# Kernel tuning notes

Hardware: AMD Instinct MI355X
Metric: run time of the kernel (lower is better)

The kernel has to match this reference:

```python
"""Hybrid decoder block with parallel head groups (Hymba-style).

One combined input projection feeds two token mixers side by side:
  * group A: QK-normed NoPE dilated sliding-window attention (LongNet mixture of
    (window, dilation) = (128,1), (512,4), (2048,16), merged per query by softmax denominators),
  * group B: mLSTM matrix memory (xLSTM) in chunkwise-parallel stabilised form, with a causal
    depthwise short convolution on q/k, per-head RMSNorm and a sigmoid output gate.
Group outputs are concatenated and mapped by one output projection, then a pre-RMSNorm SwiGLU FFN.

Inputs: x (BATCH, SEQ, D_MODEL) float32 plus per-layer parameters (leading DEPTH axis).
Output: (BATCH, SEQ, D_MODEL).
"""
import jax, jax.numpy as jnp
from jax import lax

D_MODEL = 2048
BATCH = 4
SEQ = 4096
DEPTH = 1

HEAD_DIM = 128
ATTN_HEADS = 8
MLSTM_HEADS = 8
ATTN_WIDTH = ATTN_HEADS * HEAD_DIM
MLSTM_WIDTH = MLSTM_HEADS * HEAD_DIM
MIX_WIDTH = ATTN_WIDTH + MLSTM_WIDTH
ATTN_PATTERNS = ((128, 1), (512, 4), (2048, 16))
ATTN_BLOCK = 128
MLSTM_CHUNK = 128
CONV_WIDTH = 4
FFN_HIDDEN = ((8 * D_MODEL + 3 * 256 - 1) // (3 * 256)) * 256
IN_WIDTH = 3 * ATTN_WIDTH + 4 * MLSTM_WIDTH + 2 * MLSTM_HEADS
EPS = 1e-6
MASK_VALUE = -1e30
M_INIT = -1e30


def rmsnorm(x, g):
    x32 = x.astype(jnp.float32)
    y = x32 * lax.rsqrt(jnp.mean(x32 * x32, axis=-1, keepdims=True) + EPS)
    return (y * g.astype(jnp.float32)).astype(x.dtype)


def causal_depthwise_conv(u, w, b):
    c = u.shape[-1]
    y = lax.conv_general_dilated(u, w[:, None, :].astype(u.dtype), window_strides=(1,),
                                 padding=[(CONV_WIDTH - 1, 0)],
                                 dimension_numbers=("NWC", "WIO", "NWC"),
                                 feature_group_count=c)
    return y + b.astype(u.dtype)


def strided_window_attention(q, k, v, span, dil):
    """Causal attention of each query t to keys t - j*dil, j = 0..span.
    Keys are gathered by stride: the sequence is split into its dil residue classes
    (t = i*dil + r); inside each class the pattern is a plain causal window of span steps,
    computed over banded blocks (current + previous block of ATTN_BLOCK steps).
    q, k, v: (B, S, H, Dh). Returns normalised output (B, S, H, Dh) f32 and log-denominator (B, S, H)."""
    assert span <= ATTN_BLOCK
    B, S, H, Dh = q.shape
    n = S // dil
    nb = -(-n // ATTN_BLOCK)
    n_pad = nb * ATTN_BLOCK

    def to_blocks(t):
        t = t.reshape(B, n, dil, H, Dh)
        t = jnp.pad(t, ((0, 0), (0, n_pad - n), (0, 0), (0, 0), (0, 0)))
        return t.reshape(B, nb, ATTN_BLOCK, dil, H, Dh)

    def with_prev(t):
        prev = jnp.pad(t, ((0, 0), (1, 0), (0, 0), (0, 0), (0, 0), (0, 0)))[:, :-1]
        return jnp.concatenate([prev, t], axis=2)

    qb = to_blocks(q)
    kw = with_prev(to_blocks(k))
    vw = with_prev(to_blocks(v))
    scores = jnp.einsum("bnqrhd,bnkrhd->bnrhqk", qb, kw).astype(jnp.float32)
    q_idx = jnp.arange(ATTN_BLOCK)[:, None]
    k_idx = jnp.arange(2 * ATTN_BLOCK)[None, :] - ATTN_BLOCK
    dist = q_idx - k_idx
    blk = jnp.arange(nb)[:, None, None]
    valid = (dist >= 0) & (dist <= span) & (blk * ATTN_BLOCK + k_idx >= 0)
    scores = jnp.where(valid[None, :, None, None], scores, MASK_VALUE)
    m = jnp.max(scores, axis=-1, keepdims=True)
    p = jnp.exp(scores - m)
    s = jnp.sum(p, axis=-1, keepdims=True)
    o = jnp.einsum("bnrhqk,bnkrhd->bnqrhd", p / s, vw.astype(jnp.float32))
    lse = (m + jnp.log(s))[..., 0]
    o = o.reshape(B, n_pad, dil, H, Dh)[:, :n].reshape(B, S, H, Dh)
    lse = lse.transpose(0, 1, 4, 2, 3).reshape(B, n_pad, dil, H)[:, :n].reshape(B, S, H)
    return o, lse


def dilated_window_attention(q, k, v):
    outs, lses = [], []
    for window, dil in ATTN_PATTERNS:
        o, lse = strided_window_attention(q, k, v, window // dil, dil)
        outs.append(o)
        lses.append(lse)
    alpha = jax.nn.softmax(jnp.stack(lses, axis=0), axis=0)
    out = jnp.sum(alpha[..., None] * jnp.stack(outs, axis=0), axis=0)
    return out.astype(q.dtype)


def mlstm_chunkwise(q, k, v, i_pre, f_pre):
    """Stabilised mLSTM, chunkwise-parallel. q,k,v: (B, S, H, Dh); i_pre, f_pre: (B, S, H).
    C_t = f_t C_{t-1} + i_t v_t k_t^T, n_t = f_t n_{t-1} + i_t k_t, i_t = exp(i_pre), f_t = sigmoid(f_pre),
    h_t = (C_t q_t) / max(|n_t . q_t|, 1), tracked with stabiliser m_t."""
    B, S, H, Dh = q.shape
    L = MLSTM_CHUNK
    nc = S // L

    def chunks(t):
        return t.astype(jnp.float32).transpose(0, 2, 1, 3).reshape(B, H, nc, L, Dh)

    def gchunks(t):
        return t.astype(jnp.float32).transpose(0, 2, 1).reshape(B, H, nc, L)

    qc, kc, vc = chunks(q), chunks(k) * (Dh ** -0.5), chunks(v)
    ic = gchunks(i_pre)
    b = jnp.cumsum(jax.nn.log_sigmoid(gchunks(f_pre)), axis=-1)

    b_last = b[..., -1]
    a = b_last[..., None] - b + ic
    m_chunk = jnp.max(a, axis=-1)
    wa = jnp.exp(a - m_chunk[..., None])
    kv_chunk = jnp.einsum("bhcl,bhcld,bhcle->bhcde", wa, kc, vc)
    n_chunk = jnp.einsum("bhcl,bhcld->bhcd", wa, kc)

    def step(carry, xs):
        C, nvec, m = carry
        bl, mc, kvc, nch = xs
        m_new = jnp.maximum(bl + m, mc)
        decay = jnp.exp(bl + m - m_new)
        scale = jnp.exp(mc - m_new)
        C_new = decay[..., None, None] * C + scale[..., None, None] * kvc
        n_new = decay[..., None] * nvec + scale[..., None] * nch
        return (C_new, n_new, m_new), (C, nvec, m)

    init = (jnp.zeros((B, H, Dh, Dh), jnp.float32), jnp.zeros((B, H, Dh), jnp.float32),
            jnp.full((B, H), M_INIT, jnp.float32))
    xs = (jnp.moveaxis(b_last, 2, 0), jnp.moveaxis(m_chunk, 2, 0),
          jnp.moveaxis(kv_chunk, 2, 0), jnp.moveaxis(n_chunk, 2, 0))
    _, (C_prev, n_prev, m_prev) = lax.scan(step, init, xs)
    C_prev = jnp.moveaxis(C_prev, 0, 2)
    n_prev = jnp.moveaxis(n_prev, 0, 2)
    m_prev = jnp.moveaxis(m_prev, 0, 2)

    causal = jnp.tril(jnp.ones((L, L), dtype=bool))
    log_d = jnp.where(causal, b[..., :, None] - b[..., None, :] + ic[..., None, :], MASK_VALUE)
    inter = b + m_prev[..., None]
    m_t = jnp.maximum(inter, jnp.max(log_d, axis=-1))
    w = jnp.exp(log_d - m_t[..., None]) * jnp.einsum("bhcld,bhcsd->bhcls", qc, kc)
    g = jnp.exp(inter - m_t)
    num = g[..., None] * jnp.einsum("bhcld,bhcde->bhcle", qc, C_prev) + jnp.einsum("bhcls,bhcse->bhcle", w, vc)
    den = g * jnp.einsum("bhcld,bhcd->bhcl", qc, n_prev) + jnp.sum(w, axis=-1)
    h = num / jnp.maximum(jnp.abs(den), jnp.exp(-m_t))[..., None]
    return h.reshape(B, H, S, Dh).transpose(0, 2, 1, 3).astype(q.dtype)


def setup_inputs(seed: int = 0) -> dict:
    key = jax.random.key(seed)
    ks = jax.random.split(key, 16)

    def normal(k, shape, scale):
        return jax.random.normal(k, shape, jnp.float32) * scale

    x = normal(ks[0], (BATCH, SEQ, D_MODEL), 1.0)
    norm_mix_g = 1.0 + normal(ks[1], (DEPTH, D_MODEL), 0.02)
    w_in = normal(ks[2], (DEPTH, D_MODEL, IN_WIDTH), D_MODEL ** -0.5)
    conv_w = normal(ks[3], (DEPTH, CONV_WIDTH, 2 * MLSTM_WIDTH), CONV_WIDTH ** -0.5)
    conv_b = normal(ks[4], (DEPTH, 2 * MLSTM_WIDTH), 0.02)
    i_bias = normal(ks[5], (DEPTH, MLSTM_HEADS), 0.1)
    f_bias = jnp.linspace(3.0, 6.0, MLSTM_HEADS, dtype=jnp.float32)[None] + normal(ks[6], (DEPTH, MLSTM_HEADS), 0.1)
    gate_b = jnp.concatenate([i_bias, f_bias], axis=-1)
    q_norm_g = 1.0 + normal(ks[7], (DEPTH, HEAD_DIM), 0.02)
    k_norm_g = 1.0 + normal(ks[8], (DEPTH, HEAD_DIM), 0.02)
    mlstm_norm_g = 1.0 + normal(ks[9], (DEPTH, MLSTM_HEADS, HEAD_DIM), 0.02)
    w_out = normal(ks[10], (DEPTH, MIX_WIDTH, D_MODEL), MIX_WIDTH ** -0.5)
    norm_ffn_g = 1.0 + normal(ks[11], (DEPTH, D_MODEL), 0.02)
    w_gate = normal(ks[12], (DEPTH, D_MODEL, FFN_HIDDEN), D_MODEL ** -0.5)
    w_up = normal(ks[13], (DEPTH, D_MODEL, FFN_HIDDEN), D_MODEL ** -0.5)
    w_down = normal(ks[14], (DEPTH, FFN_HIDDEN, D_MODEL), FFN_HIDDEN ** -0.5)
    return {"x": x, "norm_mix_g": norm_mix_g, "w_in": w_in, "conv_w": conv_w, "conv_b": conv_b,
            "gate_b": gate_b, "q_norm_g": q_norm_g, "k_norm_g": k_norm_g, "mlstm_norm_g": mlstm_norm_g,
            "w_out": w_out, "norm_ffn_g": norm_ffn_g, "w_gate": w_gate, "w_up": w_up, "w_down": w_down}


def reference(x, norm_mix_g, w_in, conv_w, conv_b, gate_b, q_norm_g, k_norm_g, mlstm_norm_g,
              w_out, norm_ffn_g, w_gate, w_up, w_down):
    B, S, _ = x.shape
    offsets = [ATTN_WIDTH * i for i in (1, 2, 3)] + [3 * ATTN_WIDTH + MLSTM_WIDTH * i for i in (1, 2, 3, 4)]

    def heads(t, n_heads):
        return t.reshape(B, S, n_heads, HEAD_DIM)

    for layer in range(DEPTH):
        h = rmsnorm(x, norm_mix_g[layer])
        proj = h @ w_in[layer]
        aq, ak, av, mq, mk, mv, mo, gates = jnp.split(proj, offsets, axis=-1)

        aq = rmsnorm(heads(aq, ATTN_HEADS), q_norm_g[layer]) * (HEAD_DIM ** -0.5)
        ak = rmsnorm(heads(ak, ATTN_HEADS), k_norm_g[layer])
        attn_out = dilated_window_attention(aq, ak, heads(av, ATTN_HEADS)).reshape(B, S, ATTN_WIDTH)

        mqk = jax.nn.silu(causal_depthwise_conv(jnp.concatenate([mq, mk], axis=-1), conv_w[layer], conv_b[layer]))
        mq, mk = jnp.split(mqk, 2, axis=-1)
        gates = gates + gate_b[layer]
        cell = mlstm_chunkwise(heads(mq, MLSTM_HEADS), heads(mk, MLSTM_HEADS), heads(mv, MLSTM_HEADS),
                               gates[..., :MLSTM_HEADS], gates[..., MLSTM_HEADS:])
        mlstm_out = jax.nn.sigmoid(mo) * rmsnorm(cell, mlstm_norm_g[layer]).reshape(B, S, MLSTM_WIDTH)

        x = x + jnp.concatenate([attn_out, mlstm_out], axis=-1) @ w_out[layer]

        h = rmsnorm(x, norm_ffn_g[layer])
        x = x + (jax.nn.silu(h @ w_gate[layer]) * (h @ w_up[layer])) @ w_down[layer]
    return x
```

## Files before the change

kernel.hip:

```cpp
#include <hip/hip_runtime.h>
#include <cstdio>
#include <cstdint>
namespace pg8 {
#define PG8_LAS __attribute__((address_space(3)))
typedef unsigned short bf16_t;
typedef short bf16x8 __attribute__((ext_vector_type(8)));
typedef float f32x4 __attribute__((ext_vector_type(4)));
typedef unsigned u32x4 __attribute__((ext_vector_type(4)));
constexpr int BM = 256, BK = 64, HALF = 128, HTB = HALF * BK * 2  , STAGE_BYTES = 8 * HTB, NXCD = 8, WGM = 8;

__host__ __device__ __forceinline__ int lds_byte(int r, int c) { const int st = (r >> 4) * 2 + (c >> 5), rr = r & 15, cc = c & 31, ob = rr * 64 + cc * 2; return st * 1024 + (ob ^ (((ob >> 9) & 1) << 5)); }
__host__ __device__ __forceinline__ void stage_rc(int b, int& R, int& C) { const int st = b / 1024, sb = b % 1024, swz = sb ^ (((sb >> 9) & 1) << 5); R = (st >> 1) * 16 + swz / 64; C = (st & 1) * 32 + (swz % 64) / 2; }
__host__ __device__ __forceinline__ int perm32(int rho) { const int n = rho >> 4, i = rho & 15; return 8 * (i >> 2) + 4 * n + (i & 3); }

struct Unit { int pm, pn; };
struct Gemm { const bf16_t* A; const bf16_t* Bt; int M, N, K; };

struct StaticOrder {
    int nM, nN, nwg, G, c;
    __host__ __device__ void init(int M, int N, int G_, int c_) { nM = M / BM; nN = N / BM; nwg = nM * nN; G = G_; c = c_; }
    __host__ __device__ bool next(int i, Unit& u) const {
        const long L = (long)i * G + c; if (L >= nwg) return false;
        int wgid = (int)L; { const int q = nwg / NXCD, r = nwg % NXCD, xcd = wgid % NXCD, off = wgid / NXCD; wgid = (xcd < r ? xcd * (q + 1) : r * (q + 1) + (xcd - r) * q) + off; }
        const int nig = WGM * nN, gid = wgid / nig, fm = gid * WGM, gsz = (nM - fm) < WGM ? (nM - fm) : WGM;
// ... 432 lines not shown
        while (it < NITEMS) {
            int itn = it + NGW; if (itn < NITEMS) { tb = decode(itn); p0_load(tb, vb, lane); }
            p0_emit(ta, va, scr, lane);
            it = itn; if (it >= NITEMS) break;
            itn = it + NGW; if (itn < NITEMS) { ta = decode(itn); p0_load(ta, va, lane); }
            p0_emit(tb, vb, scr, lane);
            it = itn;
        }
    }
    const float* x = in[0]; const float* nmg = in[1]; const float* gate_b = in[5];
    bf16* HB = (bf16*)(ws + WS_HB); float* GATES = (float*)(ws + WS_GATES);
    f32x4 gn[8];
#pragma unroll
    for (int j = 0; j < 8; ++j) gn[j] = *((const f32x4*)nmg + lane + 64 * j);
    if (PARTS & 2) for (int rg = vcu; rg < T / 64; rg += G) {
        const int m0 = rg * 64 + 8 * wave;
        f32x4 nv[8];
        { const GAS f32x4* xr = (const GAS f32x4*)(x + (size_t)m0 * DM) + lane;
#pragma unroll
          for (int j = 0; j < 8; ++j) nv[j] = xr[64 * j]; }
#pragma unroll 1
        for (int i = 0; i < 8; ++i) {
            f32x4 v[8]; float s = 0.f;
#pragma unroll
            for (int j = 0; j < 8; ++j) { v[j] = nv[j]; s += (v[j].x * v[j].x + v[j].y * v[j].y) + (v[j].z * v[j].z + v[j].w * v[j].w); }
            if (i < 7) { const GAS f32x4* xr = (const GAS f32x4*)(x + (size_t)(m0 + i + 1) * DM) + lane;
#pragma unroll
                for (int j = 0; j < 8; ++j) nv[j] = xr[64 * j]; }
            const float rstd = 1.0f / sqrtf(wave_sum(s) * (1.f / DM) + EPS);
            GAS unsigned long long* o8 = (GAS unsigned long long*)(HB + (size_t)(m0 + i) * DM) + lane;
#pragma unroll
            for (int j = 0; j < 8; ++j) { const f32x4 y = v[j] * rstd * gn[j]; o8[64 * j] = (unsigned long long)pk2(y.x, y.y) | ((unsigned long long)pk2(y.z, y.w) << 32); }
        }
        VM_WAIT(); __syncthreads();
        {
            const int x16 = lane & 15, g = lane >> 4, q = wave >> 1, kh = wave & 1;
            const bf16* hp = HB + (size_t)(rg * 64 + 16 * q + x16) * DM + 1024 * kh + 8 * g;
            f32x4 acc = (f32x4){0.f, 0.f, 0.f, 0.f};
#pragma unroll 8
            for (int s = 0; s < 32; ++s) {
                const bf16x8 bq = __builtin_bit_cast(bf16x8, *(const v4u*)(hp + 32 * s));
                const bf16x8 a = *(const LAS bf16x8*)(lds + wgimg(x16, 128 * kh + 4 * s + g));
                acc = mfma16(a, bq, acc);
            }
            if (kh) *(LAS f32x4*)(sm + (q * 64 + lane) * 4) = acc;
            __syncthreads();
            if (!kh) { const f32x4 o = *(const LAS f32x4*)(sm + (q * 64 + lane) * 4); const f32x4 gb = *(const f32x4*)(gate_b + 4 * g);
                *(f32x4*)(GATES + (size_t)(rg * 64 + 16 * q + x16) * 16 + 4 * g) = acc + o + gb; }
            __syncthreads();
        }
    }
}

struct AttnP { int b, h, dil, gi, r, n; };
__device__ __forceinline__ AttnP attn_decode(int L) {
    const int xc = (L & 255) >> 5, jj = L & 31, ii = L >> 8, qx = jj + 32 * ii;
    const int bh = 4 * xc + qx / 96, rem = qx % 96, gi = rem >> 5, i32 = rem & 31, sh = 2 * gi;
    AttnP p; p.gi = gi; p.dil = 1 << sh; p.b = bh >> 3; p.h = bh & 7; p.r = i32 & (p.dil - 1); p.n = i32 >> sh; return p;
}
__device__ __forceinline__ void attn_prefetch_k(const bf16* proj, const AttnP& p, int tid, v4u (&kr)[8]) {
    const unsigned vo = (unsigned)((tid >> 4) * p.dil * HD + (tid & 15) * 8) * 2u;
#pragma unroll
    for (int it = 0; it < 8; ++it) {
        const int ci = 128 * (p.n - 1) + it * 32 + ((p.n == 0 && it < 4) ? 128 : 0);
        const char* sb = (const char*)(seg_ptr(proj, S_AK, p.h) + ((size_t)p.b * SEQ + (size_t)ci * p.dil + p.r) * HD);
        kr[it] = *(const v4u*)(sb + vo);
    }
}
__device__ __forceinline__ void attn_load_q(const bf16* proj, const AttnP& p, int lane, int w, v4u (&qr)[4]) {
    const char* qb = (const char*)(seg_ptr(proj, S_AQ, p.h) + ((size_t)p.b * SEQ + (size_t)(128 * p.n + 16 * w) * p.dil + p.r) * HD);
    const unsigned qo = (unsigned)((lane & 15) * p.dil * HD + 8 * (lane >> 4)) * 2u;
#pragma unroll
    for (int s = 0; s < 4; ++s) qr[s] = *(const v4u*)(qb + qo + 64 * s);
}
__device__ __forceinline__ void attn_prefetch_v(const bf16* proj, const AttnP& p, int tid, v4u (&vr)[8]) {
    const unsigned vo = (unsigned)((tid >> 4) * p.dil * HD + (tid & 15) * 8) * 2u;
#pragma unroll
    for (int it = 0; it < 8; ++it) {
        const int ci = 128 * (p.n - 1) + it * 32 + ((p.n == 0 && it < 4) ? 128 : 0);
        const char* sb = (const char*)(seg_ptr(proj, S_AV, p.h) + ((size_t)p.b * SEQ + (size_t)ci * p.dil + p.r) * HD);
        vr[it] = *(const v4u*)(sb + vo);
    }
}
__device__ __forceinline__ void attn_write_k(LAS unsigned char* lds, int n, int tid, const v4u (&kr)[8]) {
    const int ch = tid & 15;
#pragma unroll
    for (int it = 0; it < 8; ++it) { const int row = it * 32 + (tid >> 4); v4u ko = kr[it]; if ((128 * (n - 1) + row) < 0) ko = (v4u){0u, 0u, 0u, 0u}; *(LAS v4u*)(lds + kimg(row, ch)) = ko; }
}
__device__ __forceinline__ void attn_write_v(LAS unsigned char* lds, int n, int tid, const v4u (&vr)[8]) {
    const int ch = tid & 15;
#pragma unroll
    for (int it = 0; it < 8; ++it) { const int row = it * 32 + (tid >> 4); v4u vo = vr[it]; if ((128 * (n - 1) + row) < 0) vo = (v4u){0u, 0u, 0u, 0u}; *(LAS v4u*)(lds + 65536 + vimg(row, ch)) = vo; }
}
template <bool FIRST> __device__ __forceinline__ void attn_scores(LAS unsigned char* lds, int n, const bf16x8 (&qf)[4], float cb, int lane, int w, bf16x8 (&pf)[5], float& sum) {
    const int x = lane & 15, g = lane >> 4;
    const int start = w < 6 ? w : 6;
    int kbase[4];
#pragma unroll
    for (int s = 0; s < 4; ++s) kbase[s] = (start * 16 + x) * 256 + (((4 * s + g) ^ x) << 4);
    const int qrel = 16 * w + x; sum = 0.f;
    bf16x8 ka[2][4];
#pragma unroll
    for (int h2 = 0; h2 < 2; ++h2)
#pragma unroll
        for (int s = 0; s < 4; ++s) ka[h2][s] = *(const LAS bf16x8*)(lds + kbase[s] + h2 * 4096);
#pragma unroll
    for (int i = 0; i < 5; ++i) {
        f32x4 sc[2];
#pragma unroll
        for (int h2 = 0; h2 < 2; ++h2) { sc[h2] = (f32x4){0.f, 0.f, 0.f, 0.f};
#pragma unroll
            for (int s = 0; s < 4; ++s) sc[h2] = mfma16(ka[h2][s], qf[s], sc[h2]); }
        if (i < 4) {
#pragma unroll
            for (int h2 = 0; h2 < 2; ++h2)
#pragma unroll
                for (int s = 0; s < 4; ++s) ka[h2][s] = *(const LAS bf16x8*)(lds + kbase[s] + (2 * i + 2 + h2) * 4096);
        }
        float pe[2][4];
#pragma unroll
        for (int h2 = 0; h2 < 2; ++h2)
#pragma unroll
            for (int q = 0; q < 4; ++q) {
                float e = __builtin_amdgcn_exp2f(sc[h2][q] - cb);
                if (FIRST || i == 0 || i == 4) { const int kr = (start + 2 * i + h2) * 16 + 4 * g + q - 128, dist = qrel - kr; const bool valid = (dist >= 0) && (dist <= 128) && (!FIRST || kr >= 0); e = valid ? e : 0.f; }
                pe[h2][q] = e; sum += e; }
        v4u pw; pw.x = pk2(pe[0][0], pe[0][1]); pw.y = pk2(pe[0][2], pe[0][3]); pw.z = pk2(pe[1][0], pe[1][1]); pw.w = pk2(pe[1][2], pe[1][3]);
        pf[i] = __builtin_bit_cast(bf16x8, pw);
    }
    sum += __shfl_xor(sum, 16); sum += __shfl_xor(sum, 32);
}
template <int MODE = 0> __device__ __forceinline__ void attn_pv(LAS unsigned char* lds, const AttnP& p, const bf16x8 (&pf)[5], float sum, bf16* og, float* osum, int lane, int w) {
    const int x = lane & 15, g = lane >> 4, q4 = x >> 2, p2 = x & 3;
    const size_t tq = (size_t)p.b * SEQ + (size_t)(128 * p.n + 16 * w + x) * p.dil + p.r;
    const int start = w < 6 ? w : 6;
    int vbase[8];
#pragma unroll
    for (int eb = 0; eb < 8; ++eb) vbase[eb] = 65536 + (start * 16 + 4 * g + q4) * 256 + (((2 * eb + (p2 >> 1)) ^ (((4 * g + q4) & 7) << 1)) << 4) + 8 * (p2 & 1);
    f32x4 oacc[8];
#pragma unroll
    for (int eb = 0; eb < 8; ++eb) oacc[eb] = (f32x4){0.f, 0.f, 0.f, 0.f};
#pragma unroll
    for (int i = 0; i < 5; ++i) {
        s16x4 va[8][2];
#pragma unroll
        for (int eb = 0; eb < 8; ++eb) { va[eb][0] = tr_read(lds + vbase[eb] + i * 8192); va[eb][1] = tr_read(lds + vbase[eb] + i * 8192 + 4096); }
#pragma unroll
        for (int eb = 0; eb < 8; ++eb) oacc[eb] = mfma16(cat44(va[eb][0], va[eb][1]), pf[i], oacc[eb]);
    }
    const float inv = 1.0f / sum;
    bf16* op = og + ((size_t)(p.gi * NH + p.h) * T + tq) * HD + 4 * g;
#pragma unroll
    for (int eb = 0; eb < 8; ++eb) { v2u o; o.x = pk2(oacc[eb][0] * inv, oacc[eb][1] * inv); o.y = pk2(oacc[eb][2] * inv, oacc[eb][3] * inv); if (MODE == 0) *(v2u*)(op + 16 * eb) = o; else asm volatile("" :: "v"(o.x), "v"(o.y)); }
    if (MODE == 0) { if (g == 0) osum[(size_t)(p.gi * NH + p.h) * T + tq] = sum; }
}
template <int MODE = 0> __device__ __forceinline__ void attn_phase(LAS unsigned char* lds, const bf16* proj, bf16* og, float* osum, const float* __restrict__ qg, const float* __restrict__ kg, int vcu, int G, int tid, int lane, int w) {
    int L = vcu; if (L >= 3072) return;
    float cb;
    { float mq = fmaxf(fabsf(qg[lane]), fabsf(qg[lane + 64])), mk = fmaxf(fabsf(kg[lane]), fabsf(kg[lane + 64]));
#pragma unroll
      for (int o = 32; o >= 1; o >>= 1) { mq = fmaxf(mq, __shfl_xor(mq, o)); mk = fmaxf(mk, __shfl_xor(mk, o)); }
      cb = 11.313708499f * mq * mk * LOG2E; }
    AttnP p = attn_decode(L);
    v4u kr[8], vr[8], qr[4];
    attn_prefetch_k(proj, p, tid, kr); attn_prefetch_v(proj, p, tid, vr); attn_load_q(proj, p, lane, w, qr);
    attn_write_k(lds, p.n, tid, kr);
    { const int L1 = L + G < 3072 ? L + G : L; const AttnP p1 = attn_decode(L1); attn_prefetch_k(proj, p1, tid, kr); }
    LBAR();
    for (;;) {
        const int Ln = L + G; const bool more = Ln < 3072; const int L1 = more ? Ln : L, L2 = (L + 2 * G < 3072) ? L + 2 * G : L1;
        const AttnP pn = attn_decode(L1), pnn = attn_decode(L2);
        bf16x8 qf[4];
#pragma unroll
        for (int s = 0; s < 4; ++s) qf[s] = __builtin_bit_cast(bf16x8, qr[s]);
        attn_write_v(lds, p.n, tid, vr);
        attn_prefetch_v(proj, pn, tid, vr);
        bf16x8 pf[5]; float sum;
        if (p.n == 0) attn_scores<true>(lds, p.n, qf, cb, lane, w, pf, sum); else attn_scores<false>(lds, p.n, qf, cb, lane, w, pf, sum);
        LBAR();
        attn_write_k(lds, pn.n, tid, kr);
        attn_prefetch_k(proj, pnn, tid, kr); attn_load_q(proj, pn, lane, w, qr);
        attn_pv<MODE>(lds, p, pf, sum, og, osum, lane, w);
        LBAR();
        if (!more) break;
        p = pn; L = Ln;
    }
}

__device__ __forceinline__ void gate_prepass(const float* gates, float* gs, float* sc, int idx, int lane) {
    const int c = idx & 31, bh = idx >> 5, h = bh & 7, b = bh >> 3;
    const size_t t0 = (size_t)b * SEQ + 128 * c;
    const float* g0 = gates + (t0 + lane) * 16, * g1 = gates + (t0 + 64 + lane) * 16;
    const float i0 = g0[h], f0 = g0[8 + h], i1 = g1[h], f1 = g1[8 + h];
    float v0 = fminf(f0, 0.f) - log1pf(expf(-fabsf(f0))), v1 = fminf(f1, 0.f) - log1pf(expf(-fabsf(f1)));
#pragma unroll
    for (int o = 1; o < 64; o <<= 1) { const float a0 = __shfl_up(v0, o), a1 = __shfl_up(v1, o); if (lane >= o) { v0 += a0; v1 += a1; } }
    v1 += __shfl(v0, 63);
    const float u0 = i0 - v0, u1 = i1 - v1;
    float m = fmaxf(u0, u1);
#pragma unroll
    for (int o = 32; o >= 1; o >>= 1) m = fmaxf(m, __shfl_xor(m, o));
    float* gp = gs + (size_t)idx * 256;
    gp[lane] = v0; gp[64 + lane] = v1; gp[128 + lane] = u0; gp[192 + lane] = u1;
    if (lane == 63) { sc[idx] = v1; sc[1024 + idx] = v1 + m; sc[3072 + idx] = m; }
}
__device__ __forceinline__ void load_conv_w(const float* __restrict__ convw, const float* __restrict__ convb, int cc, float (&cw)[4][8], float (&cb)[8]) {
#pragma unroll
    for (int tap = 0; tap < 4; ++tap) { const f32x4 a = *(const f32x4*)(convw + tap * 2048 + cc), c = *(const f32x4*)(convw + tap * 2048 + cc + 4);
        cw[tap][0] = a.x; cw[tap][1] = a.y; cw[tap][2] = a.z; cw[tap][3] = a.w; cw[tap][4] = c.x; cw[tap][5] = c.y; cw[tap][6] = c.z; cw[tap][7] = c.w; }
    const f32x4 a = *(const f32x4*)(convb + cc), c = *(const f32x4*)(convb + cc + 4);
    cb[0] = a.x; cb[1] = a.y; cb[2] = a.z; cb[3] = a.w; cb[4] = c.x; cb[5] = c.y; cb[6] = c.z; cb[7] = c.w;
}
__device__ __forceinline__ void stage_conv_w(LAS float* sm, const float* __restrict__ convw, const float* __restrict__ convb, int h, int tid) {
    for (int i = tid; i < 1280; i += NWAVES * 64) { const int path = i / 640, r = i - path * 640, tap = r >> 7, d = r & 127, cc = (path == 0 ? 1024 : 0) + h * 128 + d;
        sm[i] = tap < 4 ? convw[tap * 2048 + cc] : convb[cc]; }
}
__device__ __forceinline__ void load_conv_w_lds(const LAS float* sm, int path, int ch, float (&cw)[4][8], float (&cb)[8]) {
#pragma unroll
    for (int tap = 0; tap < 4; ++tap) { const f32x4 a = *(const LAS f32x4*)(sm + path * 640 + tap * 128 + ch * 8), c = *(const LAS f32x4*)(sm + path * 640 + tap * 128 + ch * 8 + 4);
        cw[tap][0] = a.x; cw[tap][1] = a.y; cw[tap][2] = a.z; cw[tap][3] = a.w; cw[tap][4] = c.x; cw[tap][5] = c.y; cw[tap][6] = c.z; cw[tap][7] = c.w; }
    const f32x4 a = *(const LAS f32x4*)(sm + path * 640 + 512 + ch * 8), c = *(const LAS f32x4*)(sm + path * 640 + 512 + ch * 8 + 4);
    cb[0] = a.x; cb[1] = a.y; cb[2] = a.z; cb[3] = a.w; cb[4] = c.x; cb[5] = c.y; cb[6] = c.z; cb[7] = c.w;
}
__device__ __forceinline__ void conv4x8(const v4u (&raw)[7], const float (&cw)[4][8], const float (&cb)[8], float (&y)[4][8]) {
#pragma unroll
    for (int i = 0; i < 4; ++i)
#pragma unroll
        for (int j = 0; j < 8; ++j) y[i][j] = cb[j];
#pragma unroll
    for (int r = 0; r < 7; ++r) { float f[8]; unpack8(raw[r], f);
#pragma unroll
        for (int i = 0; i < 4; ++i) { const int tap = r - i; if (tap >= 0 && tap < 4) {
#pragma unroll
            for (int j = 0; j < 8; ++j) y[i][j] += f[j] * cw[tap][j]; } } }
#pragma unroll
    for (int i = 0; i < 4; ++i)
#pragma unroll
        for (int j = 0; j < 8; ++j) y[i][j] = siluf(y[i][j]);
}

struct MARegs { v4u kraw[7], qraw[7], vr[4]; f32x4 u4; float umax; };
__device__ __forceinline__ void mA_prefetch(const bf16* proj, const float* gs, const float* sc, int idx, int tid, MARegs& R) {
    const int c = idx & 31, bh = idx >> 5, h = bh & 7, b = bh >> 3, rg = tid >> 4, ch = tid & 15;
    const size_t t0 = (size_t)b * SEQ + 128 * c;
    const bf16* bk3 = seg_ptr(proj, S_MK, h) + (t0 - 3) * HD, * bq3 = seg_ptr(proj, S_MQ, h) + (t0 - 3) * HD, * bv = seg_ptr(proj, S_MV, h) + t0 * HD;
    const int lo = (c == 0) ? 3 : 0;
#pragma unroll
    for (int j = 0; j < 7; ++j) { int row3 = 4 * rg + j; row3 = row3 < lo ? lo : row3;
        const unsigned vo = (unsigned)(row3 * HD + ch * 8) * 2u;
        R.kraw[j] = *(const v4u*)((const char*)bk3 + vo); R.qraw[j] = *(const v4u*)((const char*)bq3 + vo); }
    const unsigned vo = (unsigned)(4 * rg * HD + ch * 8) * 2u;
#pragma unroll
    for (int i = 0; i < 4; ++i) R.vr[i] = *(const v4u*)((const char*)(bv + i * HD) + vo);
    R.u4 = *(const f32x4*)(gs + (size_t)idx * 256 + 128 + 4 * rg);
    R.umax = __hip_atomic_load(sc + 3072 + idx, __ATOMIC_RELAXED, __HIP_MEMORY_SCOPE_AGENT);
}
__device__ __forceinline__ void mlstmA_phase(LAS unsigned char* lds, LAS float* sm, const bf16* proj, const float* gates, const float* __restrict__ convw, const float* __restrict__ convb,
                                             bf16* kvt, float* nch, float* sc, float* gs, bf16* kc, bf16* mix, int vcu, int G, int tid, int lane, int w) {
    if (vcu >= 1024) return;
    for (int idx = vcu + G * w; idx < 1024; idx += G * NWAVES) gate_prepass(gates, gs, sc, idx, lane);
    int hcur = (vcu >> 5) & 7; stage_conv_w(sm, convw, convb, hcur, tid);
    VM_WAIT(); __syncthreads();
    int idx = vcu;
    MARegs R; mA_prefetch(proj, gs, sc, idx, tid, R);
    const int x = lane & 15, g = lane >> 4, rg = tid >> 4, ch = tid & 15;
// ... 198 lines not shown
            for (int h2 = 0; h2 < 2; ++h2)
#pragma unroll
                for (int q = 0; q < 4; ++q) { const float v = (16 * (2 * i + h2) + 4 * g + q <= lq) ? sc2[h2][q] : 0.f; pe[h2][q] = v; dsum += v; }
            v4u pw; pw.x = pk2(pe[0][0], pe[0][1]); pw.y = pk2(pe[0][2], pe[0][3]); pw.z = pk2(pe[1][0], pe[1][1]); pw.w = pk2(pe[1][2], pe[1][3]);
            const bf16x8 pf = __builtin_bit_cast(bf16x8, pw);
#pragma unroll
            for (int hf = 0; hf < 2; ++hf) {
                s16x4 va[4][2];
#pragma unroll
                for (int e4 = 0; e4 < 4; ++e4) { va[e4][0] = tr_read(lds + vb[4 * hf + e4] + i * 8192); va[e4][1] = tr_read(lds + vb[4 * hf + e4] + i * 8192 + 4096); }
#pragma unroll
                for (int e4 = 0; e4 < 4; ++e4) acc[4 * hf + e4] = mfma16(cat44(va[e4][0], va[e4][1]), pf, acc[4 * hf + e4]);
            }
        }
        dsum += __shfl_xor(dsum, 16); dsum += __shfl_xor(dsum, 32);
        const float den = cs * qn + dsum, inv = 1.0f / fmaxf(fabsf(den), fl);
        float ss = 0.f;
#pragma unroll
        for (int eb = 0; eb < 8; ++eb) { acc[eb] = acc[eb] * inv; ss += (acc[eb][0] * acc[eb][0] + acc[eb][1] * acc[eb][1]) + (acc[eb][2] * acc[eb][2] + acc[eb][3] * acc[eb][3]); }
        ss += __shfl_xor(ss, 16); ss += __shfl_xor(ss, 32);
        const float rstd = __builtin_amdgcn_rsqf(ss * (1.f / HD) + EPS);
        bf16* op = mix + (t0 + lq) * DM + AW + h * 128 + 4 * g;
        const LAS float* ngp = sm + 640 + 4 * g;
#pragma unroll
        for (int eb = 0; eb < 8; ++eb) {
            const v2u mr = mor[eb]; const f32x4 gv = *(const LAS f32x4*)(ngp + 16 * eb);
            const float o0 = acc[eb][0] * rstd * gv.x * sigmf(bf_lo(mr.x)), o1 = acc[eb][1] * rstd * gv.y * sigmf(bf_hi(mr.x)), o2 = acc[eb][2] * rstd * gv.z * sigmf(bf_lo(mr.y)), o3 = acc[eb][3] * rstd * gv.w * sigmf(bf_hi(mr.y));
            v2u o; o.x = pk2(o0, o1); o.y = pk2(o2, o3); if (MODE == 0) *(v2u*)(op + 16 * eb) = o; else asm volatile("" :: "v"(o.x), "v"(o.y));
        }
        LBAR();
        if (!more) break;
        idx = idn;
    }
}

struct Args { const float* in[14]; float* out; unsigned char* ws; int ph_lo, ph_hi, li, pad; };
__global__ void __launch_bounds__(NWAVES * 64, 2) hyb_fwd(Args args) {
    extern __shared__ __attribute__((aligned(16))) unsigned char lds_raw[];
    LAS unsigned char* lds = (LAS unsigned char*)lds_raw;
    volatile LAS unsigned* MISC = (volatile LAS unsigned*)(lds + MISC_OFF);
    LAS float* sm = (LAS float*)(lds + SM_OFF);
    const int tid = threadIdx.x, lane = tid & 63, wave = __builtin_amdgcn_readfirstlane(tid >> 6);
    const int G = gridDim.x; const int bx = blockIdx.x; const int vcu = (G % 8 == 0) ? (bx % 8) * (G / 8) + bx / 8 : bx;
    unsigned char* ws = args.ws;
    gu32* ctl = (gu32*)(ws + WS_CTL);
    for (int u = tid; u < (LDS_BYTES - LDSCTL_OFF) / 4; u += NWAVES * 64) ((LAS unsigned*)(lds + LDSCTL_OFF))[u] = 0u;
    __syncthreads();
    const XcdBarrier bar = xcd_barrier_post((unsigned*)(ctl + CW_BAR) + args.li * XCD_BAR_WORDS, MISC + 8);
#define GRID_BAR() xcd_barrier(bar)
    const int lo = args.ph_lo, hi = args.ph_hi;
#ifndef PH_MASK
#define PH_MASK 0xffffff
#endif
#define IN(k) (((PH_MASK >> (k)) & 1) && lo <= (k) && (k) < hi)
#define BOTH(k) (IN(k) && IN((k) + 1))

    bf16* WIN = (bf16*)(ws + WS_WIN); bf16* WOUT = (bf16*)(ws + WS_WOUT); bf16* WGU = (bf16*)(ws + WS_WGU); bf16* WDN = (bf16*)(ws + WS_WDN);
    bf16* HB = (bf16*)(ws + WS_HB); bf16* KVT = (bf16*)(ws + WS_HB); bf16* PROJ = (bf16*)(ws + WS_PROJ); bf16* HID = (bf16*)(ws + WS_PROJ); bf16* MIX = (bf16*)(ws + WS_MIX);
    float* GATES = (float*)(ws + WS_GATES); float* LSE = (float*)(ws + WS_LSE); float* NCHK = (float*)(ws + WS_NCH); float* NPREV = (float*)(ws + WS_NPREV); float* SC = (float*)(ws + WS_SC);
    float* ROWSS = (float*)(ws + WS_CTL) + CW_ROWSS; bf16* KC = (bf16*)(ws + WS_KC); float* GS = (float*)(ws + WS_GS);
    bf16* OG = (bf16*)((unsigned char*)args.out + DO_ATT); bf16* CPT = (bf16*)((unsigned char*)args.out + DO_CPT);

    if (IN(0)) { p0_prologue<3>(lds, sm, args.in, ws, vcu, G, tid, lane, wave); if (BOTH(0)) GRID_BAR(); }
#ifdef PROBE_P0
    if (IN(8)) p0_prologue<1>(lds, sm, args.in, ws, vcu, G, tid, lane, wave);
    if (IN(9)) p0_prologue<2>(lds, sm, args.in, ws, vcu, G, tid, lane, wave);
#endif

    if (IN(1)) {
        pg8::Gemm g{HB, WIN, T, PJ, DM}; pg8::StaticOrder S; S.init(T, PJ, G, bx);
        pg8::EpiProj E{PROJ, T, args.in[6], args.in[7], sm, EPS, RSQRT_HD * LOG2E};
        pg8::gemm_phase<pg8::EpiProj, pg8::StaticOrder, true, true>(lds, g, S, E);
        if (BOTH(1)) GRID_BAR();
    }

    if (IN(2)) {
        attn_phase<0>(lds, PROJ, OG, LSE, args.in[6], args.in[7], vcu, G, tid, lane, wave);
        mlstmA_phase(lds, sm, PROJ, GATES, args.in[3], args.in[4], KVT, NCHK, SC, GS, KC, MIX, vcu, G, tid, lane, wave);
        if (BOTH(2)) GRID_BAR();
    }

#ifdef PROBE_P2
    if (IN(10)) attn_phase<0>(lds, PROJ, OG, LSE, args.in[6], args.in[7], vcu, G, tid, lane, wave);
    if (IN(11)) mlstmA_phase(lds, sm, PROJ, GATES, args.in[3], args.in[4], KVT, NCHK, SC, GS, KC, MIX, vcu, G, tid, lane, wave);
#endif
    if (IN(3)) { p3_scan_merge(KVT, NCHK, SC, CPT, NPREV, OG, LSE, MIX, vcu, G, tid); if (BOTH(3)) GRID_BAR(); }

    if (IN(4)) {
        mlstmC_phase<0>(lds, sm, PROJ, GS, KC, CPT, NPREV, SC, args.in[8], MIX, vcu, G, tid, lane, wave);
        if (BOTH(4)) GRID_BAR();
    }

#ifdef PROBE_P4
    if (IN(15)) mlstmC_phase<1>(lds, sm, PROJ, GS, KC, CPT, NPREV, SC, args.in[8], MIX, vcu, G, tid, lane, wave);
    if (IN(16)) mlstmC_phase<2>(lds, sm, PROJ, GS, KC, CPT, NPREV, SC, args.in[8], MIX, vcu, G, tid, lane, wave);
#endif
    if (IN(5)) {
        pg8::Gemm g{MIX, WOUT, T, DM, DM}; pg8::StaticOrder S; S.init(T, DM, G, bx);
        pg8::EpiRes1 E{args.in[0], args.out, HB, ROWSS, DM};
        pg8::gemm_phase<pg8::EpiRes1, pg8::StaticOrder, true, true>(lds, g, S, E);
        if (BOTH(5)) GRID_BAR();
    }

    if (IN(6)) {
        pg8::Gemm g{HB, WGU, T, 2 * FF, DM}; pg8::StaticOrder S; S.init(T, 2 * FF, G, bx);
        pg8::EpiSwi E{HID, FF, ROWSS, EPS};
        pg8::gemm_phase<pg8::EpiSwi, pg8::StaticOrder, true, true>(lds, g, S, E);
        if (BOTH(6)) GRID_BAR();
    }

#ifdef PROBE_G
    if (IN(17)) { pg8::Gemm g{PROJ, PROJ + (size_t)T * DM, T, 2 * FF, DM}; pg8::StaticOrder S; S.init(T, 2 * FF, G, bx); pg8::EpiNone E{}; pg8::gemm_phase<pg8::EpiNone, pg8::StaticOrder, true, true>(lds, g, S, E); }
    if (IN(14)) { pg8::Gemm g{HB, WGU, T, 2 * FF, DM}; pg8::StaticOrder S; S.init(T, 2 * FF, G, bx); pg8::EpiNone E{}; pg8::gemm_phase<pg8::EpiNone, pg8::StaticOrder, true, true>(lds, g, S, E); }
#endif
    if (IN(7)) {
        pg8::Gemm g{HID, WDN, T, DM, FF}; pg8::StaticOrder S; S.init(T, DM, G, bx);
        pg8::EpiRes2 E{args.out, DM};
        pg8::gemm_phase<pg8::EpiRes2, pg8::StaticOrder, true, true>(lds, g, S, E);
    }
#undef IN
#undef BOTH
}

extern "C" void kernel_launch(void* const* d_in, const int* in_sizes, int n_in, void* d_out, int out_size, void* d_ws, size_t ws_size, hipStream_t stream) {
    static int grid = 0;
    if (grid == 0) {
        if (n_in != 14 || in_sizes[0] != T * DM || out_size != T * DM || ws_size < WS_END) { fprintf(stderr, "kernel_launch: unexpected shapes (n_in %d, in0 %d, out %d, ws %zu); nothing launched\n", n_in, n_in > 0 ? in_sizes[0] : -1, out_size, ws_size); grid = -1; return; }
        int dev = 0, cus = 0, per_cu = 0;
        if (hipGetDevice(&dev) != hipSuccess || hipDeviceGetAttribute(&cus, hipDeviceAttributeMultiprocessorCount, dev) != hipSuccess) { fprintf(stderr, "kernel_launch: hipGetDevice / hipDeviceGetAttribute failed\n"); grid = -1; return; }
        if (hipFuncSetAttribute((const void*)hyb_fwd, hipFuncAttributeMaxDynamicSharedMemorySize, LDS_BYTES) != hipSuccess) { fprintf(stderr, "kernel_launch: hipFuncSetAttribute failed\n"); grid = -1; return; }
        if (hipOccupancyMaxActiveBlocksPerMultiprocessor(&per_cu, (const void*)hyb_fwd, NWAVES * 64, LDS_BYTES) != hipSuccess || per_cu < 1)
            fprintf(stderr, "kernel_launch: note: occupancy query reports %d workgroups per CU\n", per_cu);
        (void)hipGetLastError();
        grid = cus;
    }
    if (grid < 0) return;
    if (hipMemsetAsync((char*)d_ws + WS_CTL, 0, CTL_ZERO_BYTES, stream) != hipSuccess) { fprintf(stderr, "kernel_launch: hipMemsetAsync failed\n"); return; }
    Args a{};
    for (int i = 0; i < 14; ++i) a.in[i] = (const float*)d_in[i];
    a.out = (float*)d_out; a.ws = (unsigned char*)d_ws;
    static const int plist[] = PHASE_LIST;
    constexpr int NL = (int)(sizeof(plist) / sizeof(int)) / 2;
    static_assert(NL >= 1 && NL <= 16, "launch list");
    for (int li = 0; li < NL; ++li) {
        a.ph_lo = plist[2 * li]; a.ph_hi = plist[2 * li + 1]; a.li = li;
        hipLaunchKernelGGL(hyb_fwd, dim3(grid), dim3(NWAVES * 64), LDS_BYTES, stream, a);
        const hipError_t le = hipPeekAtLastError();
        if (le != hipSuccess) { fprintf(stderr, "kernel_launch: launch %d failed: %s\n", li, hipGetErrorName(le)); break; }
    }
}
```

Before: 1.852 ms.

## Restructure attention loop into single-stage fused QK/PV and flip GEMM template flag

The attention phase loses its two-stage software pipeline, which wrote K early, prefetched K two units ahead and split scores and PV across barriers. Each unit now stages K, V and Q into LDS in one step, prefetches the next unit's K/V/Q from global memory, and runs a fused kernel that does QK scores and the PV MFMA inside the same loop, so the bf16 P fragments are never kept across phases. This cuts register pressure and barrier complexity but exposes more global-load latency. Separately, the three FFN/output GEMM phases switch a gemm_phase template boolean from true to false, whose meaning is not visible in the shown code. Probe hooks for timing the load-only and compute-only attention modes are also added.

Result: no change. 1.838 ms (-0.8%).

```diff
diff --git a/kernel.hip b/kernel.hip
--- a/kernel.hip
+++ b/kernel.hip
@@ -538,23 +538,32 @@
         vr[it] = *(const v4u*)(sb + vo);
     }
 }
-__device__ __forceinline__ void attn_write_k(LAS unsigned char* lds, int n, int tid, const v4u (&kr)[8]) {
+__device__ __forceinline__ void attn_stage(LAS unsigned char* lds, const AttnP& p, int tid, const v4u (&kr)[8], const v4u (&vr)[8], const v4u (&qr)[4], bf16x8 (&qf)[4]) {
     const int ch = tid & 15;
 #pragma unroll
-    for (int it = 0; it < 8; ++it) { const int row = it * 32 + (tid >> 4); v4u ko = kr[it]; if ((128 * (n - 1) + row) < 0) ko = (v4u){0u, 0u, 0u, 0u}; *(LAS v4u*)(lds + kimg(row, ch)) = ko; }
-}
-__device__ __forceinline__ void attn_write_v(LAS unsigned char* lds, int n, int tid, const v4u (&vr)[8]) {
-    const int ch = tid & 15;
-#pragma unroll
-    for (int it = 0; it < 8; ++it) { const int row = it * 32 + (tid >> 4); v4u vo = vr[it]; if ((128 * (n - 1) + row) < 0) vo = (v4u){0u, 0u, 0u, 0u}; *(LAS v4u*)(lds + 65536 + vimg(row, ch)) = vo; }
-}
-template <bool FIRST> __device__ __forceinline__ void attn_scores(LAS unsigned char* lds, int n, const bf16x8 (&qf)[4], float cb, int lane, int w, bf16x8 (&pf)[5], float& sum) {
-    const int x = lane & 15, g = lane >> 4;
+    for (int it = 0; it < 8; ++it) {
+        const int row = it * 32 + (tid >> 4); const bool ok = (128 * (p.n - 1) + row) >= 0;
+        v4u ko = kr[it], vo = vr[it];
+        if (!ok) { ko = (v4u){0u, 0u, 0u, 0u}; vo = (v4u){0u, 0u, 0u, 0u}; }
+        *(LAS v4u*)(lds + kimg(row, ch)) = ko;
+        *(LAS v4u*)(lds + 65536 + vimg(row, ch)) = vo;
+    }
+#pragma unroll
+    for (int s = 0; s < 4; ++s) qf[s] = __builtin_bit_cast(bf16x8, qr[s]);
+}
+template <bool FIRST, int MODE = 0> __device__ __forceinline__ void attn_compute(LAS unsigned char* lds, const AttnP& p, const bf16x8 (&qf)[4], float cb, bf16* og, float* osum, int lane, int w) {
+    const int x = lane & 15, g = lane >> 4, n = p.n, q4 = x >> 2, p2 = x & 3;
+    const size_t tq = (size_t)p.b * SEQ + (size_t)(128 * n + 16 * w + x) * p.dil + p.r;
     const int start = w < 6 ? w : 6;
-    int kbase[4];
+    int kbase[4], vbase[8];
 #pragma unroll
     for (int s = 0; s < 4; ++s) kbase[s] = (start * 16 + x) * 256 + (((4 * s + g) ^ x) << 4);
-    const int qrel = 16 * w + x; sum = 0.f;
+#pragma unroll
+    for (int eb = 0; eb < 8; ++eb) vbase[eb] = 65536 + (start * 16 + 4 * g + q4) * 256 + (((2 * eb + (p2 >> 1)) ^ (((4 * g + q4) & 7) << 1)) << 4) + 8 * (p2 & 1);
+    f32x4 oacc[8];
+#pragma unroll
+    for (int eb = 0; eb < 8; ++eb) oacc[eb] = (f32x4){0.f, 0.f, 0.f, 0.f};
+    const int qrel = 16 * w + x; float sum = 0.f;
     bf16x8 ka[2][4];
 #pragma unroll
     for (int h2 = 0; h2 < 2; ++h2)
@@ -562,6 +571,9 @@
         for (int s = 0; s < 4; ++s) ka[h2][s] = *(const LAS bf16x8*)(lds + kbase[s] + h2 * 4096);
 #pragma unroll
     for (int i = 0; i < 5; ++i) {
+        s16x4 va[8][2];
+#pragma unroll
+        for (int eb = 0; eb < 8; ++eb) { va[eb][0] = tr_read(lds + vbase[eb] + i * 8192); va[eb][1] = tr_read(lds + vbase[eb] + i * 8192 + 4096); }
         f32x4 sc[2];
 #pragma unroll
         for (int h2 = 0; h2 < 2; ++h2) { sc[h2] = (f32x4){0.f, 0.f, 0.f, 0.f};
@@ -582,28 +594,11 @@
                 if (FIRST || i == 0 || i == 4) { const int kr = (start + 2 * i + h2) * 16 + 4 * g + q - 128, dist = qrel - kr; const bool valid = (dist >= 0) && (dist <= 128) && (!FIRST || kr >= 0); e = valid ? e : 0.f; }
                 pe[h2][q] = e; sum += e; }
         v4u pw; pw.x = pk2(pe[0][0], pe[0][1]); pw.y = pk2(pe[0][2], pe[0][3]); pw.z = pk2(pe[1][0], pe[1][1]); pw.w = pk2(pe[1][2], pe[1][3]);
-        pf[i] = __builtin_bit_cast(bf16x8, pw);
+        const bf16x8 pf = __builtin_bit_cast(bf16x8, pw);
+#pragma unroll
+        for (int eb = 0; eb < 8; ++eb) oacc[eb] = mfma16(cat44(va[eb][0], va[eb][1]), pf, oacc[eb]);
     }
     sum += __shfl_xor(sum, 16); sum += __shfl_xor(sum, 32);
-}
-template <int MODE = 0> __device__ __forceinline__ void attn_pv(LAS unsigned char* lds, const AttnP& p, const bf16x8 (&pf)[5], float sum, bf16* og, float* osum, int lane, int w) {
-    const int x = lane & 15, g = lane >> 4, q4 = x >> 2, p2 = x & 3;
-    const size_t tq = (size_t)p.b * SEQ + (size_t)(128 * p.n + 16 * w + x) * p.dil + p.r;
-    const int start = w < 6 ? w : 6;
-    int vbase[8];
-#pragma unroll
-    for (int eb = 0; eb < 8; ++eb) vbase[eb] = 65536 + (start * 16 + 4 * g + q4) * 256 + (((2 * eb + (p2 >> 1)) ^ (((4 * g + q4) & 7) << 1)) << 4) + 8 * (p2 & 1);
-    f32x4 oacc[8];
-#pragma unroll
-    for (int eb = 0; eb < 8; ++eb) oacc[eb] = (f32x4){0.f, 0.f, 0.f, 0.f};
-#pragma unroll
-    for (int i = 0; i < 5; ++i) {
-        s16x4 va[8][2];
-#pragma unroll
-        for (int eb = 0; eb < 8; ++eb) { va[eb][0] = tr_read(lds + vbase[eb] + i * 8192); va[eb][1] = tr_read(lds + vbase[eb] + i * 8192 + 4096); }
-#pragma unroll
-        for (int eb = 0; eb < 8; ++eb) oacc[eb] = mfma16(cat44(va[eb][0], va[eb][1]), pf[i], oacc[eb]);
-    }
     const float inv = 1.0f / sum;
     bf16* op = og + ((size_t)(p.gi * NH + p.h) * T + tq) * HD + 4 * g;
 #pragma unroll
@@ -620,23 +615,14 @@
     AttnP p = attn_decode(L);
     v4u kr[8], vr[8], qr[4];
     attn_prefetch_k(proj, p, tid, kr); attn_prefetch_v(proj, p, tid, vr); attn_load_q(proj, p, lane, w, qr);
-    attn_write_k(lds, p.n, tid, kr);
-    { const int L1 = L + G < 3072 ? L + G : L; const AttnP p1 = attn_decode(L1); attn_prefetch_k(proj, p1, tid, kr); }
-    LBAR();
     for (;;) {
-        const int Ln = L + G; const bool more = Ln < 3072; const int L1 = more ? Ln : L, L2 = (L + 2 * G < 3072) ? L + 2 * G : L1;
-        const AttnP pn = attn_decode(L1), pnn = attn_decode(L2);
         bf16x8 qf[4];
-#pragma unroll
-        for (int s = 0; s < 4; ++s) qf[s] = __builtin_bit_cast(bf16x8, qr[s]);
-        attn_write_v(lds, p.n, tid, vr);
-        attn_prefetch_v(proj, pn, tid, vr);
-        bf16x8 pf[5]; float sum;
-        if (p.n == 0) attn_scores<true>(lds, p.n, qf, cb, lane, w, pf, sum); else attn_scores<false>(lds, p.n, qf, cb, lane, w, pf, sum);
+        attn_stage(lds, p, tid, kr, vr, qr, qf);
         LBAR();
-        attn_write_k(lds, pn.n, tid, kr);
-        attn_prefetch_k(proj, pnn, tid, kr); attn_load_q(proj, pn, lane, w, qr);
-        attn_pv<MODE>(lds, p, pf, sum, og, osum, lane, w);
+        const int Ln = L + G; const bool more = Ln < 3072;
+        const AttnP pn = attn_decode(more ? Ln : L);
+        if (MODE != 2) { attn_prefetch_k(proj, pn, tid, kr); attn_prefetch_v(proj, pn, tid, vr); attn_load_q(proj, pn, lane, w, qr); }
+        if (MODE != 1) { if (p.n == 0) attn_compute<true, MODE>(lds, p, qf, cb, og, osum, lane, w); else attn_compute<false, MODE>(lds, p, qf, cb, og, osum, lane, w); }
         LBAR();
         if (!more) break;
         p = pn; L = Ln;
@@ -1001,6 +987,8 @@
 
 #ifdef PROBE_P2
     if (IN(10)) attn_phase<0>(lds, PROJ, OG, LSE, args.in[6], args.in[7], vcu, G, tid, lane, wave);
+    if (IN(12)) attn_phase<1>(lds, PROJ, OG, LSE, args.in[6], args.in[7], vcu, G, tid, lane, wave);
+    if (IN(13)) attn_phase<2>(lds, PROJ, OG, LSE, args.in[6], args.in[7], vcu, G, tid, lane, wave);
     if (IN(11)) mlstmA_phase(lds, sm, PROJ, GATES, args.in[3], args.in[4], KVT, NCHK, SC, GS, KC, MIX, vcu, G, tid, lane, wave);
 #endif
     if (IN(3)) { p3_scan_merge(KVT, NCHK, SC, CPT, NPREV, OG, LSE, MIX, vcu, G, tid); if (BOTH(3)) GRID_BAR(); }
@@ -1017,14 +1005,14 @@
     if (IN(5)) {
         pg8::Gemm g{MIX, WOUT, T, DM, DM}; pg8::StaticOrder S; S.init(T, DM, G, bx);
         pg8::EpiRes1 E{args.in[0], args.out, HB, ROWSS, DM};
-        pg8::gemm_phase<pg8::EpiRes1, pg8::StaticOrder, true, true>(lds, g, S, E);
+        pg8::gemm_phase<pg8::EpiRes1, pg8::StaticOrder, false, true>(lds, g, S, E);
         if (BOTH(5)) GRID_BAR();
     }
 
     if (IN(6)) {
         pg8::Gemm g{HB, WGU, T, 2 * FF, DM}; pg8::StaticOrder S; S.init(T, 2 * FF, G, bx);
         pg8::EpiSwi E{HID, FF, ROWSS, EPS};
-        pg8::gemm_phase<pg8::EpiSwi, pg8::StaticOrder, true, true>(lds, g, S, E);
+        pg8::gemm_phase<pg8::EpiSwi, pg8::StaticOrder, false, true>(lds, g, S, E);
         if (BOTH(6)) GRID_BAR();
     }
 
@@ -1035,7 +1023,7 @@
     if (IN(7)) {
         pg8::Gemm g{HID, WDN, T, DM, FF}; pg8::StaticOrder S; S.init(T, DM, G, bx);
         pg8::EpiRes2 E{args.out, DM};
-        pg8::gemm_phase<pg8::EpiRes2, pg8::StaticOrder, true, true>(lds, g, S, E);
+        pg8::gemm_phase<pg8::EpiRes2, pg8::StaticOrder, false, true>(lds, g, S, E);
     }
 #undef IN
 #undef BOTH
```
